# Kernel tuning notes

Hardware: AMD Instinct MI355X
Metric: run time of the kernel (lower is better)

Reference implementation:

```python
"""One layer of a bidirectional hybrid encoder trunk, applied to two request groups with shared weights.

Layer (pre-RMSNorm, plain residual adds):
  n = RMSNorm(h)
  one combined projection n @ w_in -> [diff-attn q|k|v, GQA q|k|v, gate_a, gate_b]
  mixer A: differential attention (8 heads, q1/q2/k1/k2 of dim 64, v of dim 128, learned lambda,
           per-head RMSNorm * (1 - lambda_init)), partial rotary (theta 5e5) on first quarter of dims
  mixer B: grouped-query attention (16 q heads, 4 kv heads, dim 64), per-head RMS-normalised q/k,
           2-D axial rotary (row = t // GRID_W on first half of dims, col = t % GRID_W on second half)
  both swept over 128-query blocks, bidirectional (no masks)
  each branch projected to D_MODEL, merged by per-channel sigmoid gates, then one output projection
  channel mixer: gated GELU MLP with centred depthwise conv (width 3) between up-projection and activation
  per-layer input embedding: h += (p[i] @ w_ple) * sigmoid(RMSNorm(h) @ w_ple_gate)
  final RMSNorm.
Inputs: x_prompt (BATCH, SEQ, D_MODEL), x_sample (DEC_BATCH, DEC_SEQ, D_MODEL),
        p_prompt (DEPTH, BATCH, SEQ, 256), p_sample (DEPTH, DEC_BATCH, DEC_SEQ, 256), weights.
Outputs: (y_prompt (BATCH, SEQ, D_MODEL), y_sample (DEC_BATCH, DEC_SEQ, D_MODEL)).
"""
import math
import jax, jax.numpy as jnp
from jax import lax

D_MODEL = 1024
BATCH = 2
SEQ = 8192
DEPTH = 1
DEC_BATCH = 4
DEC_SEQ = 8192

PLE_DIM = 256
GRID_W = 64
Q_BLOCK = 128
EPS = 1e-6
A_HEADS = 8
A_HEAD_DIM = 64
A_ROT_DIM = A_HEAD_DIM // 4
A_ROPE_THETA = 500000.0
B_HEADS = 16
B_KV_HEADS = 4
B_HEAD_DIM = 64
B_AXIAL_THETA = 10000.0
D_FF = 2816
CONV_W = 3

A_Q = A_HEADS * 2 * A_HEAD_DIM
A_K = A_HEADS * 2 * A_HEAD_DIM
A_V = A_HEADS * 2 * A_HEAD_DIM
B_Q = B_HEADS * B_HEAD_DIM
B_KV = B_KV_HEADS * B_HEAD_DIM
A_WIDTH = A_V
B_WIDTH = B_Q
IN_COLS = A_Q + A_K + A_V + B_Q + 2 * B_KV + 2 * D_MODEL
IN_OFFSETS = (A_Q, A_Q + A_K, A_Q + A_K + A_V, A_Q + A_K + A_V + B_Q,
              A_Q + A_K + A_V + B_Q + B_KV, A_Q + A_K + A_V + B_Q + 2 * B_KV,
              A_Q + A_K + A_V + B_Q + 2 * B_KV + D_MODEL)


def rms_norm(x, g):
    x32 = x.astype(jnp.float32)
    y = x32 * lax.rsqrt(jnp.mean(x32 * x32, axis=-1, keepdims=True) + EPS)
    return (y * g.astype(jnp.float32)).astype(x.dtype)


def rope_tables(pos, dim, theta):
    inv = theta ** (-jnp.arange(0, dim, 2, dtype=jnp.float32) / dim)
    ang = pos.astype(jnp.float32)[:, None] * inv[None, :]
    return jnp.cos(ang), jnp.sin(ang)


def rotate(x, cos, sin):
    half = x.shape[-1] // 2
    x1, x2 = x[..., :half], x[..., half:]
    c = cos[None, :, None, :].astype(x.dtype)
    s = sin[None, :, None, :].astype(x.dtype)
    return jnp.concatenate([x1 * c - x2 * s, x2 * c + x1 * s], axis=-1)


def partial_rope(x, cos, sin):
    rd = 2 * cos.shape[-1]
    return jnp.concatenate([rotate(x[..., :rd], cos, sin), x[..., rd:]], axis=-1)


def axial_rope(x, cos_r, sin_r, cos_c, sin_c):
    half = x.shape[-1] // 2
    return jnp.concatenate([rotate(x[..., :half], cos_r, sin_r),
                            rotate(x[..., half:], cos_c, sin_c)], axis=-1)


def to_blocks(x):
    b, s = x.shape[:2]
    return jnp.moveaxis(x.reshape((b, s // Q_BLOCK, Q_BLOCK) + x.shape[2:]), 1, 0)


def from_blocks(y):
    nb, b, qb = y.shape[:3]
    return jnp.moveaxis(y, 0, 1).reshape((b, nb * qb) + y.shape[3:])


def diff_attention(q1, q2, k1, k2, v, lam):
    scale = A_HEAD_DIM ** -0.5

    def block(qb):
        q1b, q2b = qb
        s1 = jnp.einsum('bqhd,bkhd->bhqk', q1b, k1).astype(jnp.float32) * scale
        s2 = jnp.einsum('bqhd,bkhd->bhqk', q2b, k2).astype(jnp.float32) * scale
        a = jax.nn.softmax(s1, axis=-1) - lam * jax.nn.softmax(s2, axis=-1)
        return jnp.einsum('bhqk,bkhe->bqhe', a.astype(v.dtype), v)

    return from_blocks(lax.map(block, (to_blocks(q1), to_blocks(q2))))


def gqa_attention(q, k, v):
    b, s = q.shape[:2]
    rep = B_HEADS // B_KV_HEADS
    scale = B_HEAD_DIM ** -0.5
    qg = q.reshape(b, s, B_KV_HEADS, rep, B_HEAD_DIM)

    def block(qb):
        sc = jnp.einsum('bqgrd,bkgd->bgrqk', qb, k).astype(jnp.float32) * scale
        pr = jax.nn.softmax(sc, axis=-1)
        return jnp.einsum('bgrqk,bkgd->bqgrd', pr.astype(v.dtype), v)

    out = from_blocks(lax.map(block, to_blocks(qg)))
    return out.reshape(b, s, B_WIDTH)


def depthwise_conv_centred(u, w, bias):
    s = u.shape[1]
    up = jnp.pad(u, ((0, 0), (1, 1), (0, 0)))
    return up[:, :s] * w[0] + up[:, 1:s + 1] * w[1] + up[:, 2:s + 2] * w[2] + bias


def encode(x, p, g_mix, w_in, lambda_q1, lambda_k1, lambda_q2, lambda_k2, g_diff, w_a,
           g_qn, g_kn, w_b, w_out, g_ffn, w_up, conv_w, conv_b, w_down,
           w_ple, g_ple, w_ple_gate, g_final):
    b, s, _ = x.shape
    rows = s // GRID_W
    pos = jnp.arange(s, dtype=jnp.int32)
    row_ids = jnp.repeat(jnp.arange(rows, dtype=jnp.int32), GRID_W)
    col_ids = jnp.tile(jnp.arange(GRID_W, dtype=jnp.int32), rows)
    cos_a, sin_a = rope_tables(pos, A_ROT_DIM, A_ROPE_THETA)
    cos_r, sin_r = rope_tables(row_ids, B_HEAD_DIM // 2, B_AXIAL_THETA)
    cos_c, sin_c = rope_tables(col_ids, B_HEAD_DIM // 2, B_AXIAL_THETA)

    h = x
    for i in range(DEPTH):
        lam_init = 0.8 - 0.6 * math.exp(-0.3 * i)
        n = rms_norm(h, g_mix[i])
        proj = n @ w_in[i]
        aq, ak, av, bq, bk, bv, ga, gb = jnp.split(proj, IN_OFFSETS, axis=-1)

        aq = aq.reshape(b, s, A_HEADS, 2, A_HEAD_DIM)
        ak = ak.reshape(b, s, A_HEADS, 2, A_HEAD_DIM)
        av = av.reshape(b, s, A_HEADS, 2 * A_HEAD_DIM)
        q1 = partial_rope(aq[..., 0, :], cos_a, sin_a)
        q2 = partial_rope(aq[..., 1, :], cos_a, sin_a)
        k1 = partial_rope(ak[..., 0, :], cos_a, sin_a)
        k2 = partial_rope(ak[..., 1, :], cos_a, sin_a)
        lam = (jnp.exp(jnp.sum(lambda_q1[i].astype(jnp.float32) * lambda_k1[i].astype(jnp.float32)))
               - jnp.exp(jnp.sum(lambda_q2[i].astype(jnp.float32) * lambda_k2[i].astype(jnp.float32)))
               + lam_init)
        oa = diff_attention(q1, q2, k1, k2, av, lam)
        oa = rms_norm(oa, g_diff[i]) * (1.0 - lam_init)
        ya = oa.reshape(b, s, A_WIDTH) @ w_a[i]

        bq = axial_rope(rms_norm(bq.reshape(b, s, B_HEADS, B_HEAD_DIM), g_qn[i]),
                        cos_r, sin_r, cos_c, sin_c)
        bk = axial_rope(rms_norm(bk.reshape(b, s, B_KV_HEADS, B_HEAD_DIM), g_kn[i]),
                        cos_r, sin_r, cos_c, sin_c)
        bv = bv.reshape(b, s, B_KV_HEADS, B_HEAD_DIM)
        yb = gqa_attention(bq, bk, bv) @ w_b[i]

        merged = jax.nn.sigmoid(ga) * ya + jax.nn.sigmoid(gb) * yb
        h = h + merged @ w_out[i]

        n2 = rms_norm(h, g_ffn[i])
        u = depthwise_conv_centred(n2 @ w_up[i], conv_w[i], conv_b[i])
        ug, uv = jnp.split(u, 2, axis=-1)
        h = h + (jax.nn.gelu(ug) * uv) @ w_down[i]

        gate = jax.nn.sigmoid(rms_norm(h, g_ple[i]) @ w_ple_gate[i])
        h = h + (p[i] @ w_ple[i]) * gate
    return rms_norm(h, g_final)


def setup_inputs(seed: int = 0) -> dict:
    key = jax.random.key(seed)
    ks = jax.random.split(key, 32)
    f32 = jnp.float32

    def dense(k, shape, fan_in):
        return jax.random.normal(k, shape, f32) * (fan_in ** -0.5)

    def gain(k, shape):
        return 1.0 + 0.01 * jax.random.normal(k, shape, f32)

    return {
        "x_prompt": jax.random.normal(ks[0], (BATCH, SEQ, D_MODEL), f32),
        "x_sample": jax.random.normal(ks[1], (DEC_BATCH, DEC_SEQ, D_MODEL), f32),
        "p_prompt": jax.random.normal(ks[2], (DEPTH, BATCH, SEQ, PLE_DIM), f32),
        "p_sample": jax.random.normal(ks[3], (DEPTH, DEC_BATCH, DEC_SEQ, PLE_DIM), f32),
        "g_mix": gain(ks[4], (DEPTH, D_MODEL)),
        "w_in": dense(ks[5], (DEPTH, D_MODEL, IN_COLS), D_MODEL),
        "lambda_q1": 0.1 * jax.random.normal(ks[6], (DEPTH, A_HEAD_DIM), f32),
        "lambda_k1": 0.1 * jax.random.normal(ks[7], (DEPTH, A_HEAD_DIM), f32),
        "lambda_q2": 0.1 * jax.random.normal(ks[8], (DEPTH, A_HEAD_DIM), f32),
        "lambda_k2": 0.1 * jax.random.normal(ks[9], (DEPTH, A_HEAD_DIM), f32),
        "g_diff": gain(ks[10], (DEPTH, 2 * A_HEAD_DIM)),
        "w_a": dense(ks[11], (DEPTH, A_WIDTH, D_MODEL), A_WIDTH),
        "g_qn": gain(ks[12], (DEPTH, B_HEAD_DIM)),
        "g_kn": gain(ks[13], (DEPTH, B_HEAD_DIM)),
        "w_b": dense(ks[14], (DEPTH, B_WIDTH, D_MODEL), B_WIDTH),
        "w_out": dense(ks[15], (DEPTH, D_MODEL, D_MODEL), D_MODEL),
        "g_ffn": gain(ks[16], (DEPTH, D_MODEL)),
        "w_up": dense(ks[17], (DEPTH, D_MODEL, 2 * D_FF), D_MODEL),
        "conv_w": dense(ks[18], (DEPTH, CONV_W, 2 * D_FF), CONV_W),
        "conv_b": 0.01 * jax.random.normal(ks[19], (DEPTH, 2 * D_FF), f32),
        "w_down": dense(ks[20], (DEPTH, D_FF, D_MODEL), D_FF),
        "w_ple": dense(ks[21], (DEPTH, PLE_DIM, D_MODEL), PLE_DIM),
        "g_ple": gain(ks[22], (DEPTH, D_MODEL)),
        "w_ple_gate": dense(ks[23], (DEPTH, D_MODEL, D_MODEL), D_MODEL),
        "g_final": gain(ks[24], (D_MODEL,)),
    }


def reference(x_prompt, x_sample, p_prompt, p_sample, g_mix, w_in, lambda_q1, lambda_k1,
              lambda_q2, lambda_k2, g_diff, w_a, g_qn, g_kn, w_b, w_out, g_ffn, w_up,
              conv_w, conv_b, w_down, w_ple, g_ple, w_ple_gate, g_final):
    y_prompt = encode(x_prompt, p_prompt, g_mix, w_in, lambda_q1, lambda_k1, lambda_q2, lambda_k2,
                      g_diff, w_a, g_qn, g_kn, w_b, w_out, g_ffn, w_up, conv_w, conv_b, w_down,
                      w_ple, g_ple, w_ple_gate, g_final)
    y_sample = encode(x_sample, p_sample, g_mix, w_in, lambda_q1, lambda_k1, lambda_q2, lambda_k2,
                      g_diff, w_a, g_qn, g_kn, w_b, w_out, g_ffn, w_up, conv_w, conv_b, w_down,
                      w_ple, g_ple, w_ple_gate, g_final)
    return (y_prompt, y_sample)
```

## Files before the change

### kernel.hip

```cpp
#include <hip/hip_runtime.h>
#include <hip/hip_cooperative_groups.h>
#include <cstdio>
#include <cstdint>
__device__ __forceinline__ int lane_id_v() { int l; asm volatile("v_mbcnt_lo_u32_b32 %0, -1, 0\n\tv_mbcnt_hi_u32_b32 %0, -1, %0" : "=v"(l)); return l; }
__device__ __forceinline__ float shx(float v, int lane, int m) { return __int_as_float(__builtin_amdgcn_ds_bpermute((lane ^ m) << 2, __float_as_int(v))); }
namespace pg8 {
#define PG8_LAS __attribute__((address_space(3)))
typedef unsigned short bf16_t;
typedef short bf16x8 __attribute__((ext_vector_type(8)));
typedef float f32x4 __attribute__((ext_vector_type(4)));
typedef unsigned u32x4 __attribute__((ext_vector_type(4)));
constexpr int BM = 256, BK = 64, HALF = 128, HTB = HALF * BK * 2  , STAGE_BYTES = 8 * HTB, NXCD = 8, WGM = 8;

__host__ __device__ __forceinline__ int lds_byte(int r, int c) { const int st = (r >> 4) * 2 + (c >> 5), rr = r & 15, cc = c & 31, ob = rr * 64 + cc * 2; return st * 1024 + (ob ^ (((ob >> 9) & 1) << 5)); }
__host__ __device__ __forceinline__ void stage_rc(int b, int& R, int& C) { const int st = b / 1024, sb = b % 1024, swz = sb ^ (((sb >> 9) & 1) << 5); R = (st >> 1) * 16 + swz / 64; C = (st & 1) * 32 + (swz % 64) / 2; }
__host__ __device__ __forceinline__ int perm32(int rho) { const int n = rho >> 4, i = rho & 15; return 8 * (i >> 2) + 4 * n + (i & 3); }

struct Unit { int pm, pn; };
struct Gemm { const bf16_t* A; const bf16_t* Bt; int M, N, K; };

struct StaticOrder {
    int nM, nN, nwg, G, c;
    __host__ __device__ void init(int M, int N, int G_, int c_) { nM = M / BM; nN = N / BM; nwg = nM * nN; G = G_; c = c_; }
    __host__ __device__ bool next(int i, Unit& u) const {
// ... 408 lines not shown
    VRD(4); SBAR(); GAPA(C1=__builtin_amdgcn_mfma_f32_32x32x16_bf16(kf[1],qr[0],negm,0,0,0), P0[6],P0[7],P0[8],P0[9],     pw0[2]=PKW(P0,4), pw0[3]=PKW(P0,6), pw0); \
    VRD(1); SBAR(); GAPA(C0=__builtin_amdgcn_mfma_f32_32x32x16_bf16(kf[2],qr[1],C0,0,0,0),   P0[10],P0[11],P0[12],P0[13], pw1[0]=PKW(P0,8), pw1[1]=PKW(P0,10), pw1); \
    VRD(5); SBAR(); GAPA(C1=__builtin_amdgcn_mfma_f32_32x32x16_bf16(kf[3],qr[1],C1,0,0,0),   P0[14],P0[15],P1[0],P1[1],   pw1[2]=PKW(P0,12),pw1[3]=PKW(P0,14), pw1); \
    VRD(2); SBAR(); GAPA(C0=__builtin_amdgcn_mfma_f32_32x32x16_bf16(kf[4],qr[2],C0,0,0,0),   P1[2],P1[3],P1[4],P1[5],     pw2[0]=PKW(P1,0), pw2[1]=PKW(P1,2), pw2); \
    VRD(6); SBAR(); GAPA(C1=__builtin_amdgcn_mfma_f32_32x32x16_bf16(kf[5],qr[2],C1,0,0,0),   P1[6],P1[7],P1[8],P1[9],     pw2[2]=PKW(P1,4), pw2[3]=PKW(P1,6), pw2); \
    VRD(3); SBAR(); GAPA(C0=__builtin_amdgcn_mfma_f32_32x32x16_bf16(kf[6],qr[3],C0,0,0,0),   P1[10],P1[11],P1[12],P1[13], pw3[0]=PKW(P1,8), pw3[1]=PKW(P1,10), pw3); \
    VRD(7); SBAR(); GAPA(C1=__builtin_amdgcn_mfma_f32_32x32x16_bf16(kf[7],qr[3],C1,0,0,0),   P1[14],P1[15],0.f,0.f,       pw3[2]=PKW(P1,12),pw3[3]=PKW(P1,14), pw3); \
    l_reg+=sacc; \
    if(GK){DMA_K((t)+3,sl_cur);} if(GV){DMA_V((t)+1,sl_next);} \
    CMASK(C0,C1,t); \
    { float a=MX3(C0[0],C0[1],C1[0]),b=MX3(C0[2],C0[3],C1[1]); a=MX3(a,C1[2],C1[3]); \
      _Pragma("unroll") for(int r=4;r<16;r+=4){a=MX3(a,C0[r],C0[r+1]);b=MX3(b,C0[r+2],C0[r+3]);a=MX3(a,C1[r],C1[r+1]);b=MX3(b,C1[r+2],C1[r+3]);} \
      float rm=__builtin_fmaxf(a,b); { auto rr=__builtin_amdgcn_permlane32_swap(__float_as_uint(rm),__float_as_uint(rm),false,false); rm=__builtin_fmaxf(__uint_as_float(rr[0]),__uint_as_float(rr[1])); } \
      resc=false; \
      if(__builtin_expect(__any(rm>(float)THRL),0)){ const float dl=__builtin_fmaxf(rm,0.f); mhat+=dl; \
        _Pragma("unroll") for(int r=0;r<16;++r){C0[r]-=dl;C1[r]-=dl;} \
        _Pragma("unroll") for(int r=0;r<16;++r)negm[r]=-mhat; asm volatile("":"+v"(negm)); \
        const float f=__builtin_amdgcn_exp2f(-dl); l_reg*=f; if(hi==0)wsf[r32]=f; resc=true; } } \
    SBAR(); \
    GAPB(o[0]=__builtin_amdgcn_mfma_f32_32x32x16_bf16(PAF(0),VFR(0),o[0],0,0,0), C0,0); \
    GAPB(o[1]=__builtin_amdgcn_mfma_f32_32x32x16_bf16(PAF(0),VFR(4),o[1],0,0,0), C0,4); \
    KRD(GL,0); GAPB(o[0]=__builtin_amdgcn_mfma_f32_32x32x16_bf16(PAF(1),VFR(1),o[0],0,0,0), C0,8); \
    KRD(GL,1); GAPB(o[1]=__builtin_amdgcn_mfma_f32_32x32x16_bf16(PAF(1),VFR(5),o[1],0,0,0), C0,12); \
    KRD(GL,2); GAPB(o[0]=__builtin_amdgcn_mfma_f32_32x32x16_bf16(PAF(2),VFR(2),o[0],0,0,0), C1,0); \
    KRD(GL,3); GAPB(o[1]=__builtin_amdgcn_mfma_f32_32x32x16_bf16(PAF(2),VFR(6),o[1],0,0,0), C1,4); \
    GAPB(o[0]=__builtin_amdgcn_mfma_f32_32x32x16_bf16(PAF(3),VFR(3),o[0],0,0,0), C1,8); \
    GAPB(o[1]=__builtin_amdgcn_mfma_f32_32x32x16_bf16(PAF(3),VFR(7),o[1],0,0,0), C1,12); \
    }while(0)
  int t=1;
  #undef CMASK
  #define CMASK(P0,P1,t) do{}while(0)
  for(;t+5<NT;t+=2){
    STEP(pB0,pB1,pA0,pA1,t,true,true,true);     WAIT_BAR(2); RESC(); ROT();
    STEP(pA0,pA1,pB0,pB1,t+1,true,true,true);   WAIT_BAR(2); RESC(); ROT();
  }
  #undef CMASK
  #define CMASK(P0,P1,t) do{}while(0)
  #define ENDW(tt) do{ if((tt)+3<NT){WAIT_BAR(2);} else if((tt)+2<NT){WAIT_BAR(1);} else {WAIT_BAR(0);} }while(0)
  for(;t+1<NT;t+=2){
    STEP(pB0,pB1,pA0,pA1,t,(t+3<NT),(t+1<NT),(t+1<NT));       ENDW(t);   RESC(); ROT();
    STEP(pA0,pA1,pB0,pB1,t+1,(t+4<NT),(t+2<NT),(t+2<NT));     ENDW(t+1); RESC(); ROT();
  }
  STEP(pB0,pB1,pA0,pA1,NT-1,false,false,false); RESC();
  { float sacc=pB0[0]+pB0[1]; _Pragma("unroll") for(int r=2;r<16;++r)sacc+=pB0[r]; _Pragma("unroll") for(int r=0;r<16;++r)sacc+=pB1[r]; l_reg+=sacc;
    pw0=(u32x4){PKW(pB0,0),PKW(pB0,2),PKW(pB0,4),PKW(pB0,6)};pw1=(u32x4){PKW(pB0,8),PKW(pB0,10),PKW(pB0,12),PKW(pB0,14)};pw2=(u32x4){PKW(pB1,0),PKW(pB1,2),PKW(pB1,4),PKW(pB1,6)};pw3=(u32x4){PKW(pB1,8),PKW(pB1,10),PKW(pB1,12),PKW(pB1,14)};
    SBAR(); pv(o,vb0+sl_cur,PAF(0),PAF(1),PAF(2),PAF(3)); }
  #undef PKW
  #undef PAF
  #undef VFR
  #undef PIN
  #undef MX3
  #undef GAPA
  #undef GAPB
  #undef EX
  #undef VRD
  #undef KRD
  #undef STEP
  #undef ENDW
  {auto rr=__builtin_amdgcn_permlane32_swap(__float_as_uint(l_reg),__float_as_uint(l_reg),false,false);l_reg=__uint_as_float(rr[0])+__uint_as_float(rr[1]);}
  if(hi==0)wsf[32+r32]=l_reg;asm volatile("s_waitcnt lgkmcnt(0)":::"memory");
  float rli[16];
  #pragma unroll
  for(int r=0;r<16;++r)rli[r]=__builtin_amdgcn_rcpf(wsf[32+crow(r,hi)]);
  bf16*Ow=Oh+(long)(q0+wid*QBLK)*po;
  { bf16*stg=(bf16*)(shm+LDS_OST)+wid*2048;
    #pragma unroll
    for(int r=0;r<16;++r){const int orow=crow(r,hi);
      #pragma unroll
      for(int d0=0;d0<2;++d0)stg[orow*64+d0*32+r32]=__float2bfloat16(o[d0][r]*rli[r]);}
    asm volatile("s_waitcnt lgkmcnt(0)":::"memory");
    #pragma unroll
    for(int i=0;i<4;++i){const int row=i*8+(lane>>3),ch=lane&7; const u32x4 v=*(const u32x4*)(stg+row*64+ch*8); ATTN_STORE16(Ow+(long)row*po+ch*8,v);} }
  asm volatile("s_waitcnt lgkmcnt(0)\n\ts_barrier":::"memory");
  #undef DMA_K
  #undef DMA_V
  #undef CMASK
  #undef START
  #undef RESC
  #undef ROT
}
#undef SBAR
#undef WAIT_BAR
}
#define LAS __attribute__((address_space(3)))
#define XB_TMO      128
#define XB_XCNT(j)  (256  + 64 * (j))
#define XB_XSUB(j)  (1280 + 64 * (j))
#define XB_XGEN(j)  (2304 + 64 * (j))
#define XB_TOP      3328
#define XB_TOPGEN   3392
#define XCD_BAR_WORDS 3456
#define XB_SPIN_CAP (1u << 18)

__device__ __forceinline__ unsigned xb_ld(unsigned* p)              { return __hip_atomic_load(p, __ATOMIC_RELAXED, __HIP_MEMORY_SCOPE_AGENT); }
__device__ __forceinline__ unsigned xb_add(unsigned* p, unsigned v) { return __hip_atomic_fetch_add(p, v, __ATOMIC_RELAXED, __HIP_MEMORY_SCOPE_AGENT); }
__device__ __forceinline__ unsigned xb_xcc_id() { return (unsigned)__builtin_amdgcn_s_getreg((3 << 11) | 20) & 0xFu; }
#define XB_SPIN(cond, bar) do { unsigned _sp = 0; while (cond) { __builtin_amdgcn_s_sleep(1); \
    if ((++_sp & 255u) == 0u) { if (xb_ld(&(bar)[XB_TMO])) break; if (_sp > XB_SPIN_CAP) { atomicAdd(&(bar)[XB_TMO], 1u); break; } } } } while (0)

struct XcdBarrier {
    unsigned* bar; unsigned x;
    volatile LAS unsigned* st; bool leader;
};

__device__ __forceinline__ XcdBarrier xcd_barrier_post(unsigned* bar, volatile LAS unsigned* st, bool leader) {
    XcdBarrier b; b.bar = bar; b.x = xb_xcc_id(); b.st = st; b.leader = leader;
    if (leader) (void)xb_add(&bar[XB_XCNT(b.x)], 1u);
    return b;
}
__device__ __forceinline__ void xcd_barrier_complete(unsigned* bar, unsigned x, unsigned& nloc, unsigned& nx) {
    const unsigned G = gridDim.x * gridDim.y * gridDim.z;
    unsigned sum, cnt, mine, sp = 0u;
    for (;;) {
        sum = 0u; cnt = 0u; mine = 0u;
#pragma unroll
        for (unsigned j = 0; j < 16; ++j) { const unsigned c = xb_ld(&bar[XB_XCNT(j)]); sum += c; cnt += (c > 0u) ? 1u : 0u; mine = (j == x) ? c : mine; }
        if (sum == G) break;
        __builtin_amdgcn_s_sleep(1);
        if ((++sp & 255u) == 0u) { if (xb_ld(&bar[XB_TMO])) break; if (sp > XB_SPIN_CAP) { atomicAdd(&bar[XB_TMO], 1u); break; } }
    }
    nloc = mine > 0u ? mine : 1u; nx = cnt > 0u ? cnt : 1u;
}

__device__ __forceinline__ void xcd_barrier(const XcdBarrier& b) {
    asm volatile("s_waitcnt vmcnt(0)" ::: "memory");
    __syncthreads();
    if (b.leader) {
        unsigned* bar = b.bar;
        __builtin_amdgcn_s_waitcnt(0);
        unsigned nloc = b.st[0], nx = b.st[1];
        if (nloc == 0u) { xcd_barrier_complete(bar, b.x, nloc, nx); b.st[0] = nloc; b.st[1] = nx; }
        const unsigned old = xb_add(&bar[XB_XSUB(b.x)], 1u);
        const unsigned gen = old / nloc;
        if (old + 1u == (gen + 1u) * nloc) {
            __builtin_amdgcn_fence(__ATOMIC_RELEASE, "agent");
            asm volatile("s_waitcnt vmcnt(0)" ::: "memory");
            const unsigned og = xb_add(&bar[XB_TOP], 1u);
            const unsigned tg = og / nx;
            if (og + 1u == (tg + 1u) * nx) xb_add(&bar[XB_TOPGEN], 1u);
            else XB_SPIN(xb_ld(&bar[XB_TOPGEN]) == tg, bar);
            __builtin_amdgcn_fence(__ATOMIC_ACQUIRE, "agent");
            xb_add(&bar[XB_XGEN(b.x)], 1u);
            asm volatile("s_waitcnt vmcnt(0)" ::: "memory");
        } else {
            XB_SPIN(xb_ld(&bar[XB_XGEN(b.x)]) == gen, bar);
            __builtin_amdgcn_fence(__ATOMIC_ACQUIRE, "agent");
            asm volatile("s_waitcnt vmcnt(0)" ::: "memory");
        }
    }
    __syncthreads();
}
#undef LAS
namespace cg = cooperative_groups;
#ifndef NCHUNK_DEF
#define NCHUNK_DEF 3
#endif
constexpr int NWAVES = 8;
constexpr int SEQ = 8192, DM = 1024, MC = 16384  , NCHUNK = NCHUNK_DEF, NPROJ = 6656, DFF = 2816, NUP = 2 * DFF, PLE = 256;
constexpr int C_AQ = 0, C_AK = 1024, C_AV = 2048, C_BQ = 3072, C_BK = 4096, C_BV = 4352, C_GA = 4608, C_GB = 5632;
constexpr float EPS = 1e-6f;
constexpr float QSCALE = 0.125f * 1.4426950408889634f;
constexpr size_t MiB = 1u << 20;
constexpr size_t WS_SS = 0;
constexpr size_t WS_TABA = 1 * MiB;
constexpr size_t WS_TABX = 1 * MiB + 512 * 1024;
constexpr size_t WS_WIN = 2 * MiB, WS_WA = 15 * MiB, WS_WB = 17 * MiB, WS_WOUT = 19 * MiB, WS_WUP = 21 * MiB, WS_WDN = 32 * MiB, WS_WPLE = 38 * MiB, WS_WPG = 39 * MiB;
// ... 97 lines not shown
#pragma unroll
    for (int j = 0; j < 4; ++j) gv[j] = ((const f32x4*)g)[lane + 64 * j];
    for (int m = gw; m < MC; m += NGW) {
        const f32x4* xr = (const f32x4*)(x + (size_t)m * DM) + lane;
        f32x4 v[4]; float s = 0.f;
#pragma unroll
        for (int j = 0; j < 4; ++j) { v[j] = xr[64 * j]; s += (v[j].x * v[j].x + v[j].y * v[j].y) + (v[j].z * v[j].z + v[j].w * v[j].w); }
        const f32x4 pv = ((const f32x4*)(p + (size_t)m * PLE))[lane];
        const float rstd = __builtin_amdgcn_rsqf(wave_sum(s, lane) * (1.f / DM) + EPS);
        v2u* o8 = (v2u*)(XN + (size_t)m * DM) + lane;
#pragma unroll
        for (int j = 0; j < 4; ++j) { const f32x4 y = v[j] * rstd * gv[j]; v2u w; w.x = pk2(y.x, y.y); w.y = pk2(y.z, y.w); o8[64 * j] = w; }
        { v2u w; w.x = pk2(pv.x, pv.y); w.y = pk2(pv.z, pv.w); ((v2u*)(PB + (size_t)m * PLE))[lane] = w; }
    }
}

__device__ __forceinline__ void phase_rope(const Ctx& F) {
    int tid_ = F.wave_s * 64 + lane_id_v(); asm volatile("" : "+v"(tid_)); const int tid = tid_, lane = tid & 63, wave = F.wave_s, gw = F.vcu * NWAVES + wave, NGW = F.G * NWAVES; (void)lane; (void)gw; (void)NGW;
    unsigned char* const ws = KWS(); (void)ws;
    bf16_t* PROJ = (bf16_t*)(ws + WS_PROJ);
    const float* tabA = (const float*)(ws + WS_TABA); const float* tabX = (const float*)(ws + WS_TABX);
    const int q4 = lane & 3;
    float gq[16], gk[16];
#pragma unroll
    for (int k = 0; k < 16; ++k) { gq[k] = KIN(12)[q4 * 16 + k]; gk[k] = KIN(13)[q4 * 16 + k]; }
    for (int m = gw; m < MC; m += NGW) {
        const int t = m & (SEQ - 1);
        bf16_t* row = PROJ + (size_t)m * NPROJ;
        float c8[8], s8[8];
        { const f32x4* tp = (const f32x4*)(tabA + t * 16); const f32x4 a = tp[0], b = tp[1], c = tp[2], d = tp[3];
          c8[0] = a.x; c8[1] = a.y; c8[2] = a.z; c8[3] = a.w; c8[4] = b.x; c8[5] = b.y; c8[6] = b.z; c8[7] = b.w;
          s8[0] = c.x; s8[1] = c.y; s8[2] = c.z; s8[3] = c.w; s8[4] = d.x; s8[5] = d.y; s8[6] = d.z; s8[7] = d.w; }
        {
            v4u* pp = (v4u*)(row + C_AQ + lane * 16); v4u a = pp[0], b = pp[1]; float x[16]; unpack16(a, b, x);
            if (q4 == 0) {
#pragma unroll
                for (int i = 0; i < 8; ++i) { const float x1 = x[i], x2 = x[8 + i]; x[i] = x1 * c8[i] - x2 * s8[i]; x[8 + i] = x2 * c8[i] + x1 * s8[i]; } }
#pragma unroll
            for (int i = 0; i < 16; ++i) x[i] *= QSCALE;
            pack16(x, a, b); pp[0] = a; pp[1] = b;
        }
        if (q4 == 0) {
            v4u* pp = (v4u*)(row + C_AK + lane * 16); v4u a = pp[0], b = pp[1]; float x[16]; unpack16(a, b, x);
#pragma unroll
            for (int i = 0; i < 8; ++i) { const float x1 = x[i], x2 = x[8 + i]; x[i] = x1 * c8[i] - x2 * s8[i]; x[8 + i] = x2 * c8[i] + x1 * s8[i]; }
            pack16(x, a, b); pp[0] = a; pp[1] = b;
        }
        float cx[16], sx[16];
        { const int pos = (q4 < 2) ? (t >> 6) : (t & 63); const f32x4* tp = (const f32x4*)(tabX + pos * 32);
#pragma unroll
          for (int j = 0; j < 4; ++j) { const f32x4 a = tp[j], b = tp[4 + j]; cx[4 * j] = a.x; cx[4 * j + 1] = a.y; cx[4 * j + 2] = a.z; cx[4 * j + 3] = a.w; sx[4 * j] = b.x; sx[4 * j + 1] = b.y; sx[4 * j + 2] = b.z; sx[4 * j + 3] = b.w; } }
        const float sgn = (q4 & 1) ? 1.f : -1.f;
        {
            v4u* pp = (v4u*)(row + C_BQ + lane * 16); v4u a = pp[0], b = pp[1]; float x[16]; unpack16(a, b, x);
            float s = 0.f;
#pragma unroll
            for (int i = 0; i < 16; ++i) s += x[i] * x[i];
            s += shx(s, lane, 1); s += shx(s, lane, 2);
            const float r = __builtin_amdgcn_rsqf(s * (1.f / 64.f) + EPS);
#pragma unroll
            for (int i = 0; i < 16; ++i) x[i] = x[i] * r * gq[i];
#pragma unroll
            for (int i = 0; i < 16; ++i) { const float o = shx(x[i], lane, 1); x[i] = (x[i] * cx[i] + sgn * o * sx[i]) * QSCALE; }
            pack16(x, a, b); pp[0] = a; pp[1] = b;
        }
        {
            v4u* pp = (v4u*)(row + C_BK + (lane & 15) * 16); v4u a = pp[0], b = pp[1]; float x[16]; unpack16(a, b, x);
            float s = 0.f;
#pragma unroll
            for (int i = 0; i < 16; ++i) s += x[i] * x[i];
            s += shx(s, lane, 1); s += shx(s, lane, 2);
            const float r = __builtin_amdgcn_rsqf(s * (1.f / 64.f) + EPS);
#pragma unroll
            for (int i = 0; i < 16; ++i) x[i] = x[i] * r * gk[i];
#pragma unroll
            for (int i = 0; i < 16; ++i) { const float o = shx(x[i], lane, 1); x[i] = x[i] * cx[i] + sgn * o * sx[i]; }
            asm volatile("" ::: "memory");
            if (lane < 16) { pack16(x, a, b); pp[0] = a; pp[1] = b; }
        }
    }
}

__device__ __forceinline__ void phase_attn(const Ctx& F, char* lds) {
    int tid_ = F.wave_s * 64 + lane_id_v(); asm volatile("" : "+v"(tid_)); const int tid = tid_, lane = tid & 63, wave = F.wave_s, gw = F.vcu * NWAVES + wave, NGW = F.G * NWAVES; (void)lane; (void)gw; (void)NGW;
    unsigned char* const ws = KWS(); (void)ws;
    using abf = attn_body::bf16;
    abf* PROJ = (abf*)(ws + WS_PROJ); abf* OA1 = (abf*)(ws + WS_OA1); abf* OA2 = (abf*)(ws + WS_OA2); abf* OB = (abf*)(ws + WS_OB);
    for (int i = 0;; ++i) {
        const int L = i * F.G + F.vcu; if (L >= 3072) break;
        const int sr = L >> 10, i4 = (L >> 8) & 3, v = L & 255, g = v >> 3, s = v & 7;
        const int qd = sr * 8 + (g >> 2), mem = g & 3, qb = i4 * 8 + s;
        const abf *Qh, *Kh, *Vh; abf* Oh; int po;
        if (qd < 8) { const int b = qd >> 2, kvh = qd & 3, qh = kvh * 4 + mem; const size_t r0 = (size_t)b * SEQ;
            Qh = PROJ + r0 * NPROJ + C_BQ + qh * 64; Kh = PROJ + r0 * NPROJ + C_BK + kvh * 64; Vh = PROJ + r0 * NPROJ + C_BV + kvh * 64; Oh = OB + r0 * DM + qh * 64; po = DM;
        } else { const int d = qd - 8, b = d >> 3, h = d & 7, j = mem >> 1, e = mem & 1; const size_t r0 = (size_t)b * SEQ;
            Qh = PROJ + r0 * NPROJ + C_AQ + h * 128 + j * 64; Kh = PROJ + r0 * NPROJ + C_AK + h * 128 + j * 64; Vh = PROJ + r0 * NPROJ + C_AV + h * 128 + e * 64;
            Oh = (j ? OA2 : OA1) + r0 * DM + h * 128 + e * 64; po = DM; }
        attn_body::attn_unit<8>(qb, Qh, Kh, Vh, Oh, NPROJ, NPROJ, NPROJ, po, lds, F.wave_s);
    }
}

__device__ __forceinline__ void phase_diffnorm(const Ctx& F) {
    int tid_ = F.wave_s * 64 + lane_id_v(); asm volatile("" : "+v"(tid_)); const int tid = tid_, lane = tid & 63, wave = F.wave_s, gw = F.vcu * NWAVES + wave, NGW = F.G * NWAVES; (void)lane; (void)gw; (void)NGW;
    unsigned char* const ws = KWS(); (void)ws;
    bf16_t* OA1 = (bf16_t*)(ws + WS_OA1); const bf16_t* OA2 = (const bf16_t*)(ws + WS_OA2);
    const float s1 = wave_sum(KIN(6)[lane] * KIN(7)[lane], lane), s2 = wave_sum(KIN(8)[lane] * KIN(9)[lane], lane);
    const float lam = __expf(s1) - __expf(s2) + 0.2f;
    float gd[16];
#pragma unroll
    for (int k = 0; k < 16; ++k) gd[k] = KIN(10)[(lane & 7) * 16 + k] * 0.8f;
    for (int m = gw; m < MC; m += NGW) {
        v4u* pp = (v4u*)(OA1 + (size_t)m * DM + lane * 16); const v4u* p2 = (const v4u*)(OA2 + (size_t)m * DM + lane * 16);
        v4u a = pp[0], b = pp[1]; const v4u c = p2[0], d = p2[1]; float x[16], y[16]; unpack16(a, b, x); unpack16(c, d, y);
        float s = 0.f;
#pragma unroll
        for (int i = 0; i < 16; ++i) { x[i] = x[i] - lam * y[i]; s += x[i] * x[i]; }
        s += shx(s, lane, 1); s += shx(s, lane, 2); s += shx(s, lane, 4);
        const float r = __builtin_amdgcn_rsqf(s * (1.f / 128.f) + EPS);
#pragma unroll
        for (int i = 0; i < 16; ++i) x[i] = x[i] * r * gd[i];
        pack16(x, a, b); pp[0] = a; pp[1] = b;
    }
}

__device__ __forceinline__ float gelu_tanh(float x) { const float u = x + 0.044715f * x * x * x; return x * __builtin_amdgcn_rcpf(1.0f + __builtin_amdgcn_exp2f(-2.302208198f * u)); }
__device__ __forceinline__ void ld8(const bf16_t* p, float (&x)[8]) { const v4u a = *(const v4u*)p; x[0] = pg8::bf_lo(a.x); x[1] = pg8::bf_hi(a.x); x[2] = pg8::bf_lo(a.y); x[3] = pg8::bf_hi(a.y); x[4] = pg8::bf_lo(a.z); x[5] = pg8::bf_hi(a.z); x[6] = pg8::bf_lo(a.w); x[7] = pg8::bf_hi(a.w); }
__device__ __forceinline__ void phase_conv(const Ctx& F) {
    int tid_ = F.wave_s * 64 + lane_id_v(); asm volatile("" : "+v"(tid_)); const int tid = tid_, lane = tid & 63, wave = F.wave_s, gw = F.vcu * NWAVES + wave, NGW = F.G * NWAVES; (void)lane; (void)gw; (void)NGW;
    unsigned char* const ws = KWS(); (void)ws;
    const bf16_t* U = (const bf16_t*)(ws + WS_U); bf16_t* ACT = (bf16_t*)(ws + WS_ACT);
    const float* cw = KIN(18); const float* cb = KIN(19);
    const int gt = F.vcu * (NWAVES * 64) + tid, NGT = F.G * NWAVES * 64;
    constexpr int NCG = DFF / 8, RUN = 16, NITEM = (MC / RUN) * NCG;
    for (int it = gt; it < NITEM; it += NGT) {
        const int cgi = it % NCG, run = it / NCG, ch0 = cgi * 8, t0 = run * RUN;
        float wg[3][8], wv[3][8], bg[8], bv[8];
#pragma unroll
        for (int k = 0; k < 3; ++k) { const f32x4 a = *(const f32x4*)(cw + k * NUP + ch0), b = *(const f32x4*)(cw + k * NUP + ch0 + 4), c = *(const f32x4*)(cw + k * NUP + DFF + ch0), d = *(const f32x4*)(cw + k * NUP + DFF + ch0 + 4);
            wg[k][0] = a.x; wg[k][1] = a.y; wg[k][2] = a.z; wg[k][3] = a.w; wg[k][4] = b.x; wg[k][5] = b.y; wg[k][6] = b.z; wg[k][7] = b.w;
            wv[k][0] = c.x; wv[k][1] = c.y; wv[k][2] = c.z; wv[k][3] = c.w; wv[k][4] = d.x; wv[k][5] = d.y; wv[k][6] = d.z; wv[k][7] = d.w; }
        { const f32x4 a = *(const f32x4*)(cb + ch0), b = *(const f32x4*)(cb + ch0 + 4), c = *(const f32x4*)(cb + DFF + ch0), d = *(const f32x4*)(cb + DFF + ch0 + 4);
          bg[0] = a.x; bg[1] = a.y; bg[2] = a.z; bg[3] = a.w; bg[4] = b.x; bg[5] = b.y; bg[6] = b.z; bg[7] = b.w; bv[0] = c.x; bv[1] = c.y; bv[2] = c.z; bv[3] = c.w; bv[4] = d.x; bv[5] = d.y; bv[6] = d.z; bv[7] = d.w; }
        float pg_[8], pv_[8], cg_[8], cv_[8], ng_[8], nv_[8];
        const bf16_t* up = U + (size_t)t0 * NUP + ch0;
        if ((t0 & (SEQ - 1)) == 0) {
#pragma unroll
            for (int k = 0; k < 8; ++k) { pg_[k] = 0.f; pv_[k] = 0.f; }
        } else { ld8(up - NUP, pg_); ld8(up - NUP + DFF, pv_); }
        ld8(up, cg_); ld8(up + DFF, cv_);
#pragma unroll 4
        for (int i = 0; i < RUN; ++i) {
            const int t = t0 + i;
            if ((t & (SEQ - 1)) == SEQ - 1) {
#pragma unroll
                for (int k = 0; k < 8; ++k) { ng_[k] = 0.f; nv_[k] = 0.f; }
            } else { ld8(up + (size_t)(i + 1) * NUP, ng_); ld8(up + (size_t)(i + 1) * NUP + DFF, nv_); }
            float o[8];
#pragma unroll
            for (int k = 0; k < 8; ++k) { const float ug = pg_[k] * wg[0][k] + cg_[k] * wg[1][k] + ng_[k] * wg[2][k] + bg[k]; const float uv = pv_[k] * wv[0][k] + cv_[k] * wv[1][k] + nv_[k] * wv[2][k] + bv[k]; o[k] = gelu_tanh(ug) * uv; }
            v4u w; w.x = pk2(o[0], o[1]); w.y = pk2(o[2], o[3]); w.z = pk2(o[4], o[5]); w.w = pk2(o[6], o[7]);
            *(v4u*)(ACT + (size_t)t * DFF + ch0) = w;
#pragma unroll
            for (int k = 0; k < 8; ++k) { pg_[k] = cg_[k]; pv_[k] = cv_[k]; cg_[k] = ng_[k]; cv_[k] = nv_[k]; }
        }
    }
}

__device__ __forceinline__ void phase_final(const Ctx& F, float* out, const float* ss3) {
    int tid_ = F.wave_s * 64 + lane_id_v(); asm volatile("" : "+v"(tid_)); const int tid = tid_, lane = tid & 63, wave = F.wave_s, gw = F.vcu * NWAVES + wave, NGW = F.G * NWAVES; (void)lane; (void)gw; (void)NGW;
    unsigned char* const ws = KWS(); (void)ws;
    const float* g = KIN(24);
    f32x4 gv[4];
#pragma unroll
    for (int j = 0; j < 4; ++j) gv[j] = ((const f32x4*)g)[lane + 64 * j];
    for (int m = gw; m < MC; m += NGW) {
        f32x4* xr = (f32x4*)(out + (size_t)m * DM) + lane;
        const float r = __builtin_amdgcn_rsqf(ss3[m] * (1.f / DM) + EPS);
#pragma unroll
        for (int j = 0; j < 4; ++j) xr[64 * j] = xr[64 * j] * r * gv[j];
    }
}
// ... 141 lines not shown
```

Baseline: 8.534 ms.

## Add 128-wide V attention kernel for differential attention to share QK softmax

Adds a new attention unit that computes one Q·K softmax per differential-attention head half and multiplies it against the full 128-wide V, replacing two separate 64-wide V passes that each recomputed the same scores. The work list for the attention phase drops from 3072 to 2048 units, and diff-attn units are routed to the new kernel. This removes redundant QK^T and exp work at the cost of doubled O accumulators, more registers and a larger V tile in LDS, which may lower occupancy. Output stores are scalar rather than staged through LDS.

```diff
diff --git a/kernel.hip b/kernel.hip
--- a/kernel.hip
+++ b/kernel.hip
@@ -514,6 +514,146 @@
 #undef SBAR
 #undef WAIT_BAR
 }
+namespace attn128 {
+using bf16 = __hip_bfloat16;
+using bf16x8 = __attribute__((ext_vector_type(8))) short;
+using s16x4  = __attribute__((ext_vector_type(4))) short;
+using f32x16 = __attribute__((ext_vector_type(16))) float;
+using u32x4  = __attribute__((ext_vector_type(4))) unsigned;
+constexpr int NW = 8, QBLK = 32, KVBLK = 64, SEQ = 8192;
+constexpr float THR = 8.f;
+constexpr size_t SHM_V = KVBLK * 128 * 2, SHM_K = KVBLK * 64 * 2, SHM_ATTN = 2 * SHM_V + 2 * SHM_K + NW * 64 * 4;
+#define KSWZ64(row, colB) ((row) * 128 + ((colB) ^ ((((row) >> 1) & 7) << 4)))
+#define SBAR() __builtin_amdgcn_sched_barrier(0)
+__device__ __forceinline__ int crow(int r, int hi) { return (r & 3) + 8 * (r >> 2) + 4 * hi; }
+__device__ __forceinline__ unsigned cvtpk(float lo, float hi) { unsigned r; asm volatile("v_cvt_pk_bf16_f32 %0, %1, %2" : "=v"(r) : "v"(lo), "v"(hi)); return r; }
+__device__ __forceinline__ void partialSM(f32x16& p0, f32x16& p1, float& m_reg, float& mn, float& alpha) {
+  float pmax = p0[0];
+#pragma unroll
+  for (int r = 1; r < 16; ++r) pmax = fmaxf(pmax, p0[r]);
+#pragma unroll
+  for (int r = 0; r < 16; ++r) pmax = fmaxf(pmax, p1[r]);
+  { auto rr = __builtin_amdgcn_permlane32_swap(__float_as_uint(pmax), __float_as_uint(pmax), false, false);
+    pmax = fmaxf(__uint_as_float(rr[0]), __uint_as_float(rr[1])); }
+  if (__builtin_expect(__all(pmax - m_reg <= THR), 1)) { mn = m_reg; alpha = 1.f; }
+  else { mn = fmaxf(m_reg, pmax); alpha = __builtin_amdgcn_exp2f(m_reg - mn); m_reg = mn; }
+#pragma unroll
+  for (int r = 0; r < 16; ++r) p0[r] = p0[r] - mn;
+#pragma unroll
+  for (int r = 0; r < 16; ++r) p1[r] = p1[r] - mn;
+#pragma unroll
+  for (int r = 0; r < 16; ++r) p0[r] = __builtin_amdgcn_exp2f(p0[r]);
+}
+__device__ __forceinline__ void finishSM(f32x16& p0, f32x16& p1, float alpha, float& l_reg, bf16x8& pa0, bf16x8& pa1, bf16x8& pa2, bf16x8& pa3) {
+#pragma unroll
+  for (int r = 0; r < 16; ++r) p1[r] = __builtin_amdgcn_exp2f(p1[r]);
+  float ps = 0;
+#pragma unroll
+  for (int r = 0; r < 16; ++r) ps += p0[r];
+#pragma unroll
+  for (int r = 0; r < 16; ++r) ps += p1[r];
+  { auto rr = __builtin_amdgcn_permlane32_swap(__float_as_uint(ps), __float_as_uint(ps), false, false);
+    ps = __uint_as_float(rr[0]) + __uint_as_float(rr[1]); }
+  l_reg = l_reg * alpha + ps;
+#define PK4(P, BASE, OUT) do { unsigned a0 = cvtpk(P[BASE + 0], P[BASE + 1]), a1 = cvtpk(P[BASE + 2], P[BASE + 3]);   \
+    unsigned b0 = cvtpk(P[BASE + 4], P[BASE + 5]), b1 = cvtpk(P[BASE + 6], P[BASE + 7]);                              \
+    auto r0 = __builtin_amdgcn_permlane32_swap(a0, b0, false, false); auto r1 = __builtin_amdgcn_permlane32_swap(a1, b1, false, false); \
+    u32x4 w = {r0[0], r1[0], r0[1], r1[1]}; OUT = *reinterpret_cast<bf16x8*>(&w); } while (0)
+  PK4(p0, 0, pa0); PK4(p0, 8, pa1); PK4(p1, 0, pa2); PK4(p1, 8, pa3);
+#undef PK4
+}
+__device__ __forceinline__ void qkt(f32x16& p0, f32x16& p1, const char* Ks, const bf16x8* qr, int r32, int hi) {
+  p0 = f32x16{}; p1 = f32x16{};
+#pragma unroll
+  for (int d0 = 0; d0 < 4; ++d0) { const int cb = (d0 * 16 + hi * 8) * 2;
+    bf16x8 b0 = *reinterpret_cast<const bf16x8*>(Ks + KSWZ64(r32, cb));
+    bf16x8 b1 = *reinterpret_cast<const bf16x8*>(Ks + KSWZ64(32 + r32, cb));
+    p0 = __builtin_amdgcn_mfma_f32_32x32x16_bf16(b0, qr[d0], p0, 0, 0, 0);
+    p1 = __builtin_amdgcn_mfma_f32_32x32x16_bf16(b1, qr[d0], p1, 0, 0, 0); }
+}
+__device__ __forceinline__ int v_st(int k, int c) { const int kk = (k & ~0xC) | ((k & 4) << 1) | ((k & 8) >> 1); return ((kk >> 3) * 4 + (c >> 5)) * 512 + ((kk & 7) * 32 + (c & 31)) * 2; }
+__device__ __forceinline__ int v_rd_base(int lane) { return ((lane & 3) << 3) | (((lane >> 2) & 3) << 6) | (((lane >> 4) & 1) << 5) | (((lane >> 5) & 1) << 8); }
+constexpr int v_rd_off(int d0, int ks, int half) { return d0 * 512 + ks * 4096 + half * 2048; }
+template <int OFF> __device__ __forceinline__ s16x4 tr_read(int vb) { s16x4 r; asm volatile("ds_read_b64_tr_b16 %0, %1 offset:%2" : "=&v"(r) : "v"(vb), "i"(OFF) : "memory"); return r; }
+template <int D0> __device__ __forceinline__ void pv_one(f32x16& od, int vb, bf16x8 pa0, bf16x8 pa1, bf16x8 pa2, bf16x8 pa3) {
+  const s16x4 l0 = tr_read<v_rd_off(D0, 0, 0)>(vb), h0 = tr_read<v_rd_off(D0, 0, 1)>(vb), l1 = tr_read<v_rd_off(D0, 1, 0)>(vb), h1 = tr_read<v_rd_off(D0, 1, 1)>(vb);
+  const s16x4 l2 = tr_read<v_rd_off(D0, 2, 0)>(vb), h2 = tr_read<v_rd_off(D0, 2, 1)>(vb), l3 = tr_read<v_rd_off(D0, 3, 0)>(vb), h3 = tr_read<v_rd_off(D0, 3, 1)>(vb);
+  asm volatile("s_waitcnt lgkmcnt(0)" ::: "memory"); SBAR();
+#define PK(L, H) (bf16x8){L[0], L[1], L[2], L[3], H[0], H[1], H[2], H[3]}
+  od = __builtin_amdgcn_mfma_f32_32x32x16_bf16(pa0, PK(l0, h0), od, 0, 0, 0);
+  od = __builtin_amdgcn_mfma_f32_32x32x16_bf16(pa1, PK(l1, h1), od, 0, 0, 0);
+  od = __builtin_amdgcn_mfma_f32_32x32x16_bf16(pa2, PK(l2, h2), od, 0, 0, 0);
+  od = __builtin_amdgcn_mfma_f32_32x32x16_bf16(pa3, PK(l3, h3), od, 0, 0, 0);
+#undef PK
+}
+__device__ __forceinline__ void pv_d0(f32x16* o, int vb, bf16x8 pa0, bf16x8 pa1, bf16x8 pa2, bf16x8 pa3) {
+  pv_one<0>(o[0], vb, pa0, pa1, pa2, pa3); pv_one<1>(o[1], vb, pa0, pa1, pa2, pa3); pv_one<2>(o[2], vb, pa0, pa1, pa2, pa3); pv_one<3>(o[3], vb, pa0, pa1, pa2, pa3);
+}
+__device__ __forceinline__ void attn128_unit(int qb, const bf16* __restrict__ Qh, const bf16* __restrict__ Kh, const bf16* __restrict__ Vh, bf16* __restrict__ Oh,
+                                             int pq, int pk, int pv_, int po, char* lds, int wave_s) {
+  int tid_ = wave_s * 64 + lane_id_v(); asm volatile("" : "+v"(tid_));
+  const int tid = tid_, wid = wave_s, lane = tid & 63, r32 = lane & 31, hi = lane >> 5;
+  char* V_lds = lds; char* K_lds = lds + 2 * SHM_V;
+  float* ws = (float*)(lds + 2 * SHM_V + 2 * SHM_K) + wid * 64; float* li_l = ws; float* al_l = ws + 32;
+  float m_reg = -1e30f, l_reg = 0; f32x16 o[4] = {}; bf16x8 qr[4];
+  const bf16* Qw = Qh + (long)(qb * 256 + wid * QBLK + r32) * pq + hi * 8;
+#pragma unroll
+  for (int d0 = 0; d0 < 4; ++d0) qr[d0] = *reinterpret_cast<const bf16x8*>(Qw + d0 * 16);
+  const int sr = tid >> 4, sc = (tid & 15) * 8, vst0 = v_st(sr, sc), vst1 = v_st(32 + sr, sc);
+  const int kr = tid >> 3, kc = (tid & 7) * 8, kst = KSWZ64(kr, kc * 2);
+  const int vb0 = (int)(uintptr_t)V_lds + v_rd_base(lane);
+  struct { bf16x8 vs0, vs1, ks0; } sr_[2];
+#define SLOAD(i, k0) do { sr_[i].vs0 = *reinterpret_cast<const bf16x8*>(&Vh[(long)((k0) + sr) * pv_ + sc]); sr_[i].vs1 = *reinterpret_cast<const bf16x8*>(&Vh[(long)((k0) + 32 + sr) * pv_ + sc]); \
+    sr_[i].ks0 = *reinterpret_cast<const bf16x8*>(&Kh[(long)((k0) + kr) * pk + kc]); } while (0)
+#define SWRITE(b, i) do { *(bf16x8*)(V_lds + (b) * SHM_V + vst0) = sr_[i].vs0; *(bf16x8*)(V_lds + (b) * SHM_V + vst1) = sr_[i].vs1; \
+    *(bf16x8*)(K_lds + (b) * SHM_K + kst) = sr_[i].ks0; } while (0)
+#define SWAIT() asm volatile("s_waitcnt vmcnt(3)" ::: "memory")
+#define RESC(a) do { if (__any((a) < 1.f)) { if (hi == 0) al_l[r32] = (a); asm volatile("s_waitcnt lgkmcnt(0)" ::: "memory"); \
+    _Pragma("unroll") for (int d = 0; d < 4; ++d) _Pragma("unroll") for (int r = 0; r < 16; ++r) o[d][r] *= al_l[crow(r, hi)]; } } while (0)
+  f32x16 pA0, pA1, pB0, pB1; float mnA, mnB, alA, alB; bf16x8 pa0, pa1, pa2, pa3; constexpr int NT = SEQ / KVBLK;
+  constexpr int SE = 0, SO = 1;
+  SLOAD(SE, 0); asm volatile("s_waitcnt vmcnt(0)" ::: "memory"); SWRITE(0, SE); __syncthreads();
+  qkt(pA0, pA1, K_lds, qr, r32, hi); partialSM(pA0, pA1, m_reg, mnA, alA);
+  SLOAD(SO, KVBLK); SLOAD(SE, 2 * KVBLK);
+  SWAIT(); SWRITE(1, SO); __syncthreads();
+  for (int j = 1; j + 1 < NT; j += 2) {
+    SBAR(); qkt(pB0, pB1, K_lds + SHM_K, qr, r32, hi);
+    finishSM(pA0, pA1, alA, l_reg, pa0, pa1, pa2, pa3); SBAR();
+    SLOAD(SO, (j + 2) * KVBLK); SBAR();
+    pv_d0(o, vb0, pa0, pa1, pa2, pa3); partialSM(pB0, pB1, m_reg, mnB, alB);
+    __syncthreads(); SWAIT(); SWRITE(0, SE);
+    RESC(alB); __syncthreads();
+    SBAR(); qkt(pA0, pA1, K_lds, qr, r32, hi);
+    finishSM(pB0, pB1, alB, l_reg, pa0, pa1, pa2, pa3); SBAR();
+    if (j + 3 < NT) SLOAD(SE, (j + 3) * KVBLK); SBAR();
+    pv_d0(o, vb0 + (int)SHM_V, pa0, pa1, pa2, pa3); partialSM(pA0, pA1, m_reg, mnA, alA);
+    __syncthreads(); SWAIT(); SWRITE(1, SO);
+    RESC(alA); __syncthreads();
+  }
+  SBAR(); qkt(pB0, pB1, K_lds + SHM_K, qr, r32, hi);
+  finishSM(pA0, pA1, alA, l_reg, pa0, pa1, pa2, pa3); SBAR();
+  pv_d0(o, vb0, pa0, pa1, pa2, pa3); partialSM(pB0, pB1, m_reg, mnB, alB);
+  __syncthreads(); RESC(alB);
+  finishSM(pB0, pB1, alB, l_reg, pa0, pa1, pa2, pa3); SBAR();
+  pv_d0(o, vb0 + (int)SHM_V, pa0, pa1, pa2, pa3);
+  if (hi == 0) li_l[r32] = l_reg; asm volatile("s_waitcnt lgkmcnt(0)" ::: "memory");
+  float rli[16];
+#pragma unroll
+  for (int r = 0; r < 16; ++r) rli[r] = __builtin_amdgcn_rcpf(li_l[crow(r, hi)]);
+  bf16* Ow = Oh + (long)(qb * 256 + wid * QBLK) * po;
+#pragma unroll
+  for (int r = 0; r < 16; ++r) { const int orow = crow(r, hi);
+#pragma unroll
+    for (int d0 = 0; d0 < 4; ++d0) Ow[(long)orow * po + d0 * 32 + r32] = __float2bfloat16(o[d0][r] * rli[r]); }
+  __syncthreads();
+#undef SLOAD
+#undef SWRITE
+#undef SWAIT
+#undef RESC
+}
+#undef KSWZ64
+#undef SBAR
+}
 #define LAS __attribute__((address_space(3)))
 #define XB_TMO      128
 #define XB_XCNT(j)  (256  + 64 * (j))
@@ -777,21 +917,16 @@
 }
 
 __device__ __forceinline__ void phase_attn(const Ctx& F, char* lds) {
-    int tid_ = F.wave_s * 64 + lane_id_v(); asm volatile("" : "+v"(tid_)); const int tid = tid_, lane = tid & 63, wave = F.wave_s, gw = F.vcu * NWAVES + wave, NGW = F.G * NWAVES; (void)lane; (void)gw; (void)NGW;
-    unsigned char* const ws = KWS(); (void)ws;
     using abf = attn_body::bf16;
+    unsigned char* const ws = KWS();
     abf* PROJ = (abf*)(ws + WS_PROJ); abf* OA1 = (abf*)(ws + WS_OA1); abf* OA2 = (abf*)(ws + WS_OA2); abf* OB = (abf*)(ws + WS_OB);
     for (int i = 0;; ++i) {
-        const int L = i * F.G + F.vcu; if (L >= 3072) break;
-        const int sr = L >> 10, i4 = (L >> 8) & 3, v = L & 255, g = v >> 3, s = v & 7;
-        const int qd = sr * 8 + (g >> 2), mem = g & 3, qb = i4 * 8 + s;
-        const abf *Qh, *Kh, *Vh; abf* Oh; int po;
-        if (qd < 8) { const int b = qd >> 2, kvh = qd & 3, qh = kvh * 4 + mem; const size_t r0 = (size_t)b * SEQ;
-            Qh = PROJ + r0 * NPROJ + C_BQ + qh * 64; Kh = PROJ + r0 * NPROJ + C_BK + kvh * 64; Vh = PROJ + r0 * NPROJ + C_BV + kvh * 64; Oh = OB + r0 * DM + qh * 64; po = DM;
-        } else { const int d = qd - 8, b = d >> 3, h = d & 7, j = mem >> 1, e = mem & 1; const size_t r0 = (size_t)b * SEQ;
-            Qh = PROJ + r0 * NPROJ + C_AQ + h * 128 + j * 64; Kh = PROJ + r0 * NPROJ + C_AK + h * 128 + j * 64; Vh = PROJ + r0 * NPROJ + C_AV + h * 128 + e * 64;
-            Oh = (j ? OA2 : OA1) + r0 * DM + h * 128 + e * 64; po = DM; }
-        attn_body::attn_unit<8>(qb, Qh, Kh, Vh, Oh, NPROJ, NPROJ, NPROJ, po, lds, F.wave_s);
+        const int L = i * F.G + F.vcu; if (L >= 2048) break;
+        const int i4 = (L >> 8) & 3, v = L & 255, g = v >> 3, s = v & 7, qb = i4 * 8 + s;
+        if (L < 1024) { const int qd = g >> 2, mem = g & 3, b = qd >> 2, kvh = qd & 3, qh = kvh * 4 + mem; const size_t r0 = (size_t)b * SEQ;
+            attn_body::attn_unit<8>(qb, PROJ + r0 * NPROJ + C_BQ + qh * 64, PROJ + r0 * NPROJ + C_BK + kvh * 64, PROJ + r0 * NPROJ + C_BV + kvh * 64, OB + r0 * DM + qh * 64, NPROJ, NPROJ, NPROJ, DM, lds, F.wave_s);
+        } else { const int bh = g >> 1, j = g & 1, b = bh >> 3, h = bh & 7; const size_t r0 = (size_t)b * SEQ;
+            attn128::attn128_unit(qb, PROJ + r0 * NPROJ + C_AQ + h * 128 + j * 64, PROJ + r0 * NPROJ + C_AK + h * 128 + j * 64, PROJ + r0 * NPROJ + C_AV + h * 128, (j ? OA2 : OA1) + r0 * DM + h * 128, NPROJ, NPROJ, NPROJ, DM, lds, F.wave_s); }
     }
 }
 
```

After: 7.983 ms. 1.07x faster.
